# Performance work log

Hardware: AMD Instinct MI355X
Metric: run time of the kernel (lower is better)

## Reference

```python
import math
import jax, jax.numpy as jnp
from jax import lax
import numpy as np

D_MODEL = 1024
BATCH = 2
SEQ = 8192
DEPTH = 4

CTX_LEN = 256
GRID_W = 64
EPS = 1e-6
ROPE_BASE = 10000.0
ROPE_DIM = 32
Q_BLOCK = 128
CHUNK = 64

MLA_HEADS = 4
MLA_Q_RANK = 256
MLA_KV_RANK = 128
MLA_NOPE = 64
MLA_ROPE = ROPE_DIM
MLA_V = 64
MLA_SCALE = (MLA_NOPE + MLA_ROPE) ** -0.5

DIFF_HEADS = 4
DIFF_DK = ROPE_DIM
DIFF_DV = 2 * DIFF_DK
DIFF_SCALE = DIFF_DK ** -0.5

HGRN_HEADS = 8
HGRN_DK = 64
HGRN_DV = 64

MLA_WIDTH = MLA_HEADS * MLA_V
DIFF_WIDTH = DIFF_HEADS * DIFF_DV
HGRN_WIDTH = HGRN_HEADS * HGRN_DV
MIX_WIDTH = MLA_WIDTH + DIFF_WIDTH + HGRN_WIDTH

D_FF = (((8 * D_MODEL + 2) // 3 + 255) // 256) * 256

IN_SIZES = (
    MLA_Q_RANK, MLA_KV_RANK, MLA_ROPE,
    DIFF_HEADS * 2 * DIFF_DK, DIFF_HEADS * 2 * DIFF_DK, DIFF_WIDTH,
    HGRN_HEADS * HGRN_DK, HGRN_HEADS * HGRN_DK, HGRN_HEADS * HGRN_DK,
    HGRN_WIDTH, HGRN_WIDTH,
)
IN_WIDTH = sum(IN_SIZES)
IN_OFFSETS = tuple(int(o) for o in np.cumsum(IN_SIZES)[:-1])


def rms_norm(x, g):
    xf = x.astype(jnp.float32)
    y = xf * lax.rsqrt(jnp.mean(xf * xf, axis=-1, keepdims=True) + EPS)
    return (y * g.astype(jnp.float32)).astype(x.dtype)


def modulate(x, shift, scale):
    return x * (1 + scale) + shift


def heads(a, n_heads):
    b, t, _ = a.shape
    return a.reshape(b, t, n_heads, -1).transpose(0, 2, 1, 3)


def merge_heads(a):
    b, h, t, d = a.shape
    return a.transpose(0, 2, 1, 3).reshape(b, t, h * d)


def axial_rope_tables(rows):
    t = jnp.arange(rows * GRID_W)
    row = (t // GRID_W).astype(jnp.float32)
    col = (t % GRID_W).astype(jnp.float32)
    n_freq = ROPE_DIM // 4
    freqs = ROPE_BASE ** (-jnp.arange(n_freq, dtype=jnp.float32) / n_freq)
    ang_r = row[:, None] * freqs
    ang_c = col[:, None] * freqs
    return (jnp.cos(ang_r), jnp.sin(ang_r), jnp.cos(ang_c), jnp.sin(ang_c))


def rope_1d(x, cos, sin):
    x1, x2 = jnp.split(x, 2, axis=-1)
    cos = cos.astype(x.dtype)
    sin = sin.astype(x.dtype)
    return jnp.concatenate([x1 * cos - x2 * sin, x2 * cos + x1 * sin], axis=-1)


def rope_2d(x, rope):
    cos_r, sin_r, cos_c, sin_c = rope
    x_row, x_col = jnp.split(x, 2, axis=-1)
    return jnp.concatenate([rope_1d(x_row, cos_r, sin_r), rope_1d(x_col, cos_c, sin_c)], axis=-1)


def layer_lower_bounds(raw):
    p = jax.nn.softmax(raw.astype(jnp.float32), axis=0)
    cum = jnp.cumsum(p, axis=0)
    return cum - cum[0:1]


def log_forget(z, lb):
    z = z.astype(jnp.float32)
    return jnp.logaddexp(jnp.log(lb), jnp.log1p(-lb) + jax.nn.log_sigmoid(z))


def sweep_query_blocks(fn, *qs):
    b, h, t = qs[0].shape[:3]
    nb = t // Q_BLOCK
    blocks = tuple(jnp.moveaxis(a.reshape(b, h, nb, Q_BLOCK, a.shape[-1]), 2, 0) for a in qs)
    o = lax.map(lambda xs: fn(*xs), blocks)
    return jnp.moveaxis(o, 0, 2).reshape(b, h, t, o.shape[-1])


def softmax_attention(q, k, v, scale):
    def one(qb):
        s = jnp.einsum('bhqd,bhkd->bhqk', qb, k).astype(jnp.float32) * scale
        p = jax.nn.softmax(s, axis=-1).astype(v.dtype)
        return jnp.einsum('bhqk,bhkd->bhqd', p, v)
    return sweep_query_blocks(one, q)


def differential_attention(q1, q2, k1, k2, v, lam):
    def one(qb1, qb2):
        s1 = jnp.einsum('bhqd,bhkd->bhqk', qb1, k1).astype(jnp.float32) * DIFF_SCALE
        s2 = jnp.einsum('bhqd,bhkd->bhqk', qb2, k2).astype(jnp.float32) * DIFF_SCALE
        p = jax.nn.softmax(s1, axis=-1) - lam * jax.nn.softmax(s2, axis=-1)
        return jnp.einsum('bhqk,bhkd->bhqd', p.astype(v.dtype), v)
    return sweep_query_blocks(one, q1, q2)


def diff_head_out(o, g, lam_init):
    return merge_heads(rms_norm(o, g) * (1 - lam_init))


def gla_chunk_scan(q, k, v, log_f, s0):
    b, h, t, dk = q.shape
    n = t // CHUNK

    def chunks(a):
        return jnp.moveaxis(a.reshape(b, h, n, CHUNK, a.shape[-1]), 2, 0)

    incl = jnp.tril(jnp.ones((CHUNK, CHUNK), dtype=bool))[:, :, None]

    def step(state, xs):
        qc, kc, vc, gc = xs
        cum = jnp.cumsum(gc, axis=2)
        o_inter = jnp.einsum('bhtk,bhkv->bhtv', qc * jnp.exp(cum), state)
        rel = cum[:, :, :, None, :] - cum[:, :, None, :, :]
        decay = jnp.exp(jnp.where(incl, rel, -jnp.inf))
        scores = jnp.einsum('bhtk,bhsk,bhtsk->bhts', qc, kc, decay)
        o_intra = jnp.einsum('bhts,bhsv->bhtv', scores, vc)
        last = cum[:, :, -1, :]
        k_to_end = kc * jnp.exp(last[:, :, None, :] - cum)
        new_state = jnp.exp(last)[..., None] * state + jnp.einsum('bhsk,bhsv->bhkv', k_to_end, vc)
        return new_state, o_inter + o_intra

    final, o = lax.scan(step, s0, (chunks(q), chunks(k), chunks(v), chunks(log_f)))
    o = jnp.moveaxis(o, 0, 2).reshape(b, h, t, v.shape[-1])
    return o, final


def hgrn_bidirectional(f, s0_fwd, s0_bwd):
    q, v = f['hgrn_q'], f['hgrn_v']
    lf_f, lf_b = f['hgrn_lf_fwd'], f['hgrn_lf_bwd']
    o_f, s_f = gla_chunk_scan(q, -jnp.expm1(lf_f), v, lf_f, s0_fwd)
    flip = lambda a: jnp.flip(a, axis=2)
    o_b, s_b = gla_chunk_scan(flip(q), flip(-jnp.expm1(lf_b)), flip(v), flip(lf_b), s0_bwd)
    return o_f + flip(o_b), s_f, s_b


def hgrn_head_out(o, g, gain):
    return merge_heads(rms_norm(o, gain)).astype(g.dtype) * jax.nn.silu(g)


def stream_features(h, lw, rope):
    proj = h @ lw['w_in']
    cq, ckv, kr, dq, dk, dv, hq, hf_fwd, hf_bwd, hi, hg = jnp.split(proj, IN_OFFSETS, axis=-1)
    b, t, _ = h.shape
    q = heads(rms_norm(cq, lw['g_q_norm']) @ lw['w_uq'], MLA_HEADS)
    kv = heads(rms_norm(ckv, lw['g_kv_norm']) @ lw['w_ukv'], MLA_HEADS)
    q_nope, q_rope = jnp.split(q, [MLA_NOPE], axis=-1)
    k_nope, mla_v = jnp.split(kv, [MLA_NOPE], axis=-1)
    k_rope = kr[:, None]
    dq = dq.reshape(b, t, DIFF_HEADS, 2, DIFF_DK).transpose(0, 2, 3, 1, 4)
    dk = dk.reshape(b, t, DIFF_HEADS, 2, DIFF_DK).transpose(0, 2, 3, 1, 4)
    if rope is not None:
        q_rope = rope_2d(q_rope, rope)
        k_rope = rope_2d(k_rope, rope)
        dq = rope_2d(dq, rope)
        dk = rope_2d(dk, rope)
    mla_q = jnp.concatenate([q_nope, q_rope], axis=-1)
    mla_k = jnp.concatenate([k_nope, jnp.broadcast_to(k_rope, (b, MLA_HEADS, t, MLA_ROPE))], axis=-1)
    lf_fwd = heads(log_forget(hf_fwd, lw['lb'][0]), HGRN_HEADS)
    lf_bwd = heads(log_forget(hf_bwd, lw['lb'][1]), HGRN_HEADS)
    return {
        'mla_q': mla_q, 'mla_k': mla_k, 'mla_v': mla_v,
        'diff_q1': dq[:, :, 0], 'diff_q2': dq[:, :, 1],
        'diff_k1': dk[:, :, 0], 'diff_k2': dk[:, :, 1],
        'diff_v': heads(dv, DIFF_HEADS),
        'hgrn_q': heads(jax.nn.silu(hq), HGRN_HEADS).astype(jnp.float32),
        'hgrn_v': heads(hi, HGRN_HEADS).astype(jnp.float32),
        'hgrn_lf_fwd': lf_fwd, 'hgrn_lf_bwd': lf_bwd,
        'hgrn_g': hg,
    }


def token_mixers(fl, fc, lw, lam, lam_init, with_ctx_out):
    cat = lambda a, b_: jnp.concatenate([a, b_], axis=2)
    mla_l = merge_heads(softmax_attention(fl['mla_q'], cat(fc['mla_k'], fl['mla_k']),
                                          cat(fc['mla_v'], fl['mla_v']), MLA_SCALE))
    diff_l = diff_head_out(differential_attention(
        fl['diff_q1'], fl['diff_q2'], cat(fc['diff_k1'], fl['diff_k1']), cat(fc['diff_k2'], fl['diff_k2']),
        cat(fc['diff_v'], fl['diff_v']), lam), lw['g_diff_norm'], lam_init)
    b = fc['hgrn_q'].shape[0]
    zeros = jnp.zeros((b, HGRN_HEADS, HGRN_DK, HGRN_DV), jnp.float32)
    o_c, s_cf, s_cb = hgrn_bidirectional(fc, zeros, zeros)
    o_l, _, _ = hgrn_bidirectional(fl, s_cf, s_cb)
    hgrn_l = hgrn_head_out(o_l, fl['hgrn_g'], lw['g_hgrn_norm'])
    mix_l = jnp.concatenate([mla_l, diff_l, hgrn_l], axis=-1)
    if not with_ctx_out:
        return mix_l, None
    mla_c = merge_heads(softmax_attention(fc['mla_q'], fc['mla_k'], fc['mla_v'], MLA_SCALE))
    diff_c = diff_head_out(differential_attention(
        fc['diff_q1'], fc['diff_q2'], fc['diff_k1'], fc['diff_k2'], fc['diff_v'], lam),
        lw['g_diff_norm'], lam_init)
    hgrn_c = hgrn_head_out(o_c, fc['hgrn_g'], lw['g_hgrn_norm'])
    mix_c = jnp.concatenate([mla_c, diff_c, hgrn_c], axis=-1)
    return mix_l, mix_c


def swiglu(h, w_gate, w_up, w_down):
    return (jax.nn.silu(h @ w_gate) * (h @ w_up)) @ w_down


def setup_inputs(seed: int = 0) -> dict:
    key = jax.random.key(seed)
    ks = jax.random.split(key, 24)
    f32 = jnp.float32

    def nrm(k, shape, scale):
        return jax.random.normal(k, shape, f32) * scale

    def gain(k, shape):
        return 1.0 + 0.05 * jax.random.normal(k, shape, f32)

    return {
        'x': nrm(ks[0], (BATCH, SEQ, D_MODEL), 1.0),
        'c': nrm(ks[1], (BATCH, D_MODEL), 1.0),
        'ctx': nrm(ks[2], (BATCH, CTX_LEN, D_MODEL), 1.0),
        'c_ctx': nrm(ks[3], (D_MODEL,), 1.0),
        'w_ada': nrm(ks[4], (DEPTH, D_MODEL, 6 * D_MODEL), 0.5 * D_MODEL ** -0.5),
        'b_ada': nrm(ks[5], (DEPTH, 6 * D_MODEL), 0.02),
        'g_norm1': gain(ks[6], (DEPTH, D_MODEL)),
        'g_norm2': gain(ks[7], (DEPTH, D_MODEL)),
        'w_in': nrm(ks[8], (DEPTH, D_MODEL, IN_WIDTH), D_MODEL ** -0.5),
        'g_q_norm': gain(ks[9], (DEPTH, MLA_Q_RANK)),
        'w_uq': nrm(ks[10], (DEPTH, MLA_Q_RANK, MLA_HEADS * (MLA_NOPE + MLA_ROPE)), MLA_Q_RANK ** -0.5),
        'g_kv_norm': gain(ks[11], (DEPTH, MLA_KV_RANK)),
        'w_ukv': nrm(ks[12], (DEPTH, MLA_KV_RANK, MLA_HEADS * (MLA_NOPE + MLA_V)), MLA_KV_RANK ** -0.5),
        'diff_lambda': nrm(ks[13], (DEPTH, 4, DIFF_DK), 0.1),
        'g_diff_norm': gain(ks[14], (DEPTH, DIFF_DV)),
        'hgrn_lower_bounds': nrm(ks[15], (DEPTH, 2, HGRN_HEADS * HGRN_DK), 0.1),
        'g_hgrn_norm': gain(ks[16], (DEPTH, HGRN_DV)),
        'w_out': nrm(ks[17], (DEPTH, MIX_WIDTH, D_MODEL), MIX_WIDTH ** -0.5),
        'w_ffn_gate': nrm(ks[18], (DEPTH, D_MODEL, D_FF), D_MODEL ** -0.5),
        'w_ffn_up': nrm(ks[19], (DEPTH, D_MODEL, D_FF), D_MODEL ** -0.5),
        'w_ffn_down': nrm(ks[20], (DEPTH, D_FF, D_MODEL), D_FF ** -0.5),
        'g_final': gain(ks[21], (D_MODEL,)),
    }
# ... rest of the reference not shown
```

## Files before the change

### kernel.hip

```cpp
#include <hip/hip_runtime.h>
#include <hip/hip_cooperative_groups.h>
#include <cstdio>
namespace cg = cooperative_groups;

typedef __attribute__((ext_vector_type(8))) __bf16 bf8;
typedef __attribute__((ext_vector_type(4))) __bf16 bf4;
typedef __attribute__((ext_vector_type(4))) float f4;

#define XCD_BAR_WORDS_C 3456
#define NB 2
#define SEQ 8192
#define CTXL 256
#define PT 8448
#define NTOK 16896
#define DM 1024
#define INW 3744
#define INWP 3840
#define DFF 2816
#define NCH 132
#define LDH 1088
#define LDF 2880
#define LOG2E 1.4426950408889634f
#define EPSN 1e-6f
#define SMEM_BYTES 66064
// ... 170 lines not shown
    red[(kg * 3 + 0) * 32 + col] = a0; red[(kg * 3 + 1) * 32 + col] = a1; red[(kg * 3 + 2) * 32 + col] = a2;
    __syncthreads();
    if (tid < 96) {
      int v = tid >> 5, cc = tid & 31;
      float s = p.b_ada[l * 6144 + n0 + cc];
#pragma unroll
      for (int q = 0; q < 8; ++q) s += red[(q * 3 + v) * 32 + cc];
      p.mod()[(size_t)(l * 3 + v) * 6144 + n0 + cc] = s;
    }
    __syncthreads();
  }
}

__device__ __forceinline__ void conv_tile(const float* __restrict__ src, int K, int N, int kt, int nt, __bf16* __restrict__ dst, int dld, int mode,
                          const float* __restrict__ kscale, char* smem) {
  float* tile = (float*)smem;
  const int tid = tid_();
  __syncthreads();
  {
    int r = tid >> 3, c4 = tid & 7;
#pragma unroll
    for (int i = 0; i < 2; ++i) {
      float4 v = *(const float4*)(src + (size_t)(kt * 64 + r + 32 * i) * N + nt * 32 + c4 * 4);
      float* t = tile + (r + 32 * i) * 33 + c4 * 4;
      t[0] = v.x; t[1] = v.y; t[2] = v.z; t[3] = v.w;
    }
  }
  __syncthreads();
  {
    int nr = tid >> 3, kc = tid & 7;
    int n = nt * 32 + nr;
    int row = n;
    if (mode == 1) row = (n >> 4) * 32 + (n & 15);
    else if (mode == 2) row = (n >> 4) * 32 + 16 + (n & 15);
    bf8 o;
#pragma unroll
    for (int j = 0; j < 8; ++j) {
      float v = tile[(kc * 8 + j) * 33 + nr];
      if (kscale) v *= kscale[kt * 64 + kc * 8 + j];
      o[j] = (__bf16)v;
    }
    *(bf8*)(dst + (size_t)row * dld + kt * 64 + kc * 8) = o;
  }
}

__device__ __forceinline__ void conv_item(const Params& p, int l, int it, char* smem) {
  const float* src; int K, N, ntn, mode = 0, dld; __bf16* dst; const float* ks = nullptr;
  if (it < 1872) { src = p.w_in + (size_t)l * DM * INW; K = DM; N = INW; ntn = 117; dst = p.wt_in(); dld = LDH; }
  else if (it < 1920) { it -= 1872; src = p.w_uq + (size_t)l * 256 * 384; K = 256; N = 384; ntn = 12; dst = p.wt_uq(); dld = 256; ks = p.g_q_norm + l * 256; }
  else if (it < 1952) { it -= 1920; src = p.w_ukv + (size_t)l * 128 * 512; K = 128; N = 512; ntn = 16; dst = p.wt_ukv(); dld = 128; ks = p.g_kv_norm + l * 128; }
  else if (it < 2464) { it -= 1952; src = p.w_out + (size_t)l * DM * DM; K = DM; N = DM; ntn = 32; dst = p.wt_out(); dld = LDH; }
  else if (it < 3872) { it -= 2464; src = p.w_gate + (size_t)l * DM * DFF; K = DM; N = DFF; ntn = 88; dst = p.wt_gu(); mode = 1; dld = LDH; }
  else if (it < 5280) { it -= 3872; src = p.w_up + (size_t)l * DM * DFF; K = DM; N = DFF; ntn = 88; dst = p.wt_gu(); mode = 2; dld = LDH; }
  else { it -= 5280; src = p.w_down + (size_t)l * DFF * DM; K = DFF; N = DM; ntn = 32; dst = p.wt_down(); dld = LDF; }
  conv_tile(src, K, N, it / ntn, it % ntn, dst, dld, mode, ks, smem);
}

__device__ __forceinline__ void norm_item(const Params& p, int l, int which, int item) {
  const int lane = tid_() & 63, wave = tid_() >> 6;
  const int tok0 = item * 16 + wave * 4;
  const int b = tok0 / PT, pp = tok0 - b * PT;
  const int v = pp < CTXL ? 2 : b;
  const float* g = (which ? p.g_norm2 : p.g_norm1) + l * DM;
  const float* md = p.mod() + (size_t)(l * 3 + v) * 6144 + (which ? 3072 : 0);
  f4 a[4], sh[4];
#pragma unroll
  for (int i = 0; i < 4; ++i) {
    int k = i * 256 + lane * 4;
    f4 gg = *(const f4*)(g + k), sc = *(const f4*)(md + 1024 + k);
    sh[i] = *(const f4*)(md + k);
    a[i] = gg * (1.f + sc);
  }
  f4 xv[4][4];
#pragma unroll
  for (int r = 0; r < 4; ++r) {
    const float* xr = xrow(p, tok0 + r);
#pragma unroll
    for (int i = 0; i < 4; ++i) xv[r][i] = *(const f4*)(xr + i * 256 + lane * 4);
  }
#pragma unroll
  for (int r = 0; r < 4; ++r) {
    float ss = 0.f;
#pragma unroll
    for (int i = 0; i < 4; ++i)
      ss += xv[r][i][0] * xv[r][i][0] + xv[r][i][1] * xv[r][i][1] + xv[r][i][2] * xv[r][i][2] + xv[r][i][3] * xv[r][i][3];
    ss = wave_sum(ss);
    float rstd = rsqrtf(ss * (1.f / DM) + EPSN);
#pragma unroll
    for (int i = 0; i < 4; ++i) {
      f4 h = xv[r][i] * rstd * a[i] + sh[i];
      bf4 o; o[0] = (__bf16)h[0]; o[1] = (__bf16)h[1]; o[2] = (__bf16)h[2]; o[3] = (__bf16)h[3];
      *(bf4*)(p.hb() + (size_t)(tok0 + r) * LDH + i * 256 + lane * 4) = o;
    }
  }
}

__device__ __forceinline__ void final_norm_item(const Params& p, int item) {
  const int lane = tid_() & 63, wave = tid_() >> 6;
  const int row0 = item * 16 + wave * 4;
  f4 g[4];
#pragma unroll
  for (int i = 0; i < 4; ++i) g[i] = *(const f4*)(p.g_final + i * 256 + lane * 4);
  f4 xv[4][4];
#pragma unroll
  for (int r = 0; r < 4; ++r)
#pragma unroll
    for (int i = 0; i < 4; ++i) xv[r][i] = *(const f4*)(p.out + (size_t)(row0 + r) * DM + i * 256 + lane * 4);
#pragma unroll
  for (int r = 0; r < 4; ++r) {
    float ss = 0.f;
#pragma unroll
    for (int i = 0; i < 4; ++i)
      ss += xv[r][i][0] * xv[r][i][0] + xv[r][i][1] * xv[r][i][1] + xv[r][i][2] * xv[r][i][2] + xv[r][i][3] * xv[r][i][3];
    ss = wave_sum(ss);
    float rstd = rsqrtf(ss * (1.f / DM) + EPSN);
#pragma unroll
    for (int i = 0; i < 4; ++i) *(f4*)(p.out + (size_t)(row0 + r) * DM + i * 256 + lane * 4) = xv[r][i] * rstd * g[i];
  }
}

#define GLD 72
enum { EPI_IN = 0, EPI_UQ, EPI_UKV, EPI_OUT, EPI_UP, EPI_DOWN, EPI_OUT_AT, EPI_DOWN_AT };

__device__ __forceinline__ f4 rope4(const Params& p, f4 a, int prow, int axis, int r) {
  f4 o;
#pragma unroll
  for (int reg = 0; reg < 4; ++reg) {
    float pv = __uint_as_float(__builtin_amdgcn_update_dpp(0u, __float_as_uint(a[reg]), 0x128, 0xf, 0xf, false));
    int t = prow + reg - CTXL;
    int pos = axis ? (t & 63) : (t >> 6);
    float2 cs = ((const float2*)p.rope())[pos * 8 + (r & 7)];
    o[reg] = (r & 8) ? a[reg] * cs.x + pv * cs.y : a[reg] * cs.x - pv * cs.y;
  }
  return o;
}
__device__ __forceinline__ bf4 pack4(f4 a) {
  bf4 o; o[0] = (__bf16)a[0]; o[1] = (__bf16)a[1]; o[2] = (__bf16)a[2]; o[3] = (__bf16)a[3];
  return o;
}

template <int EPI>
__device__ __forceinline__ void gemm_epilogue(const Params& p, int l, f4 (&acc)[4][4], int m0, int n0, int wm, int wn, int lane,
                                              const float* rowss) {
  const int r = lane & 15, g = lane >> 4;
  const int b = m0 / PT;
  const int pp0 = m0 - b * PT;
  const bool lat = pp0 >= CTXL;
  const int v = lat ? b : 2;
  const float* md = p.mod() + (size_t)(l * 3 + v) * 6144;
  const int prow0 = pp0 + wm * 64 + 4 * g;
  const int tok0 = b * PT + prow0;
  constexpr int STEP = (EPI == EPI_UP) ? 2 : 1;
  if constexpr (EPI == EPI_OUT || EPI == EPI_DOWN) {
    const int prow_t = pp0 + wm * 64 + r;
    float* xb = (lat ? p.out + (size_t)(b * SEQ + prow_t - CTXL) * DM : p.xc() + (size_t)(b * CTXL + prow_t) * DM) + n0 + wn * 64 + 4 * g;
    f4 gt[4], xin[4][4];
#pragma unroll
    for (int ni = 0; ni < 4; ++ni) gt[ni] = *(const f4*)(md + (EPI == EPI_OUT ? 2048 : 5120) + n0 + wn * 64 + ni * 16 + 4 * g);
#pragma unroll
    for (int mi = 0; mi < 4; ++mi)
#pragma unroll
      for (int ni = 0; ni < 4; ++ni) xin[mi][ni] = *(const f4*)(xb + (size_t)(mi * 16) * DM + ni * 16);
#pragma unroll
    for (int mi = 0; mi < 4; ++mi)
#pragma unroll
      for (int ni = 0; ni < 4; ++ni) *(f4*)(xb + (size_t)(mi * 16) * DM + ni * 16) = xin[mi][ni] + gt[ni] * acc[mi][ni];
    return;
  }
  float tla[4] = {0.f, 0.f, 0.f, 0.f}, tl1[4] = {0.f, 0.f, 0.f, 0.f};
  if constexpr (EPI == EPI_IN) {
#pragma unroll
    for (int ni = 0; ni < 4; ++ni) {
      const int c0 = n0 + wn * 64 + ni * 16;
      if (c0 >= 1696 && c0 < 2720) {
        const int dir = c0 >= 2208;
        const int n1 = c0 + r - (dir ? 2208 : 1696);
        tla[ni] = p.llb()[(l * 2 + dir) * 512 + n1];
        tl1[ni] = p.l1mlb()[(l * 2 + dir) * 512 + n1];
      }
    }
  }
#pragma unroll 1
  for (int ni = 0; ni < 4; ni += STEP) {
    const int col0 = n0 + wn * 64 + ni * 16;
    const int col = col0 + r;
    if constexpr (EPI == EPI_IN) {
      if (col0 < 384) {
        __bf16* dst = col0 < 256 ? p.cq() + col : p.ckv() + (col - 256);
        const int ld = col0 < 256 ? 256 : 128;
#pragma unroll
        for (int mi = 0; mi < 4; ++mi)
#pragma unroll
          for (int q = 0; q < 4; ++q) dst[(size_t)(tok0 + mi * 16 + q) * ld] = (__bf16)acc[mi][0][q];
      } else if (col0 < 416) {
        f4 v[4];
#pragma unroll
        for (int mi = 0; mi < 4; ++mi) {
          v[mi] = acc[mi][0];
          if (lat) v[mi] = rope4(p, v[mi], prow0 + mi * 16, (col0 - 384) >> 4, r);
        }
#pragma unroll
        for (int mi = 0; mi < 4; ++mi)
#pragma unroll
          for (int h = 0; h < 4; ++h)
#pragma unroll
            for (int q = 0; q < 4; ++q) p.km()[((size_t)(b * 4 + h) * PT + prow0 + mi * 16 + q) * 96 + 64 + col - 384] = (__bf16)v[mi][q];
      } else if (col0 < 928) {
        const bool isq = col0 < 672;
        const int n1 = col - (isq ? 416 : 672);
        const int head = n1 >> 6, map = (n1 >> 5) & 1, d = n1 & 31;
        __bf16* dst = (isq ? p.qd() : p.kd()) + ((size_t)((b * 4 + head) * 2 + map) * PT) * 32 + d;
        const float sc = isq ? 0.17677669529663687f * LOG2E : 1.f;
        f4 v[4];
#pragma unroll
        for (int mi = 0; mi < 4; ++mi) {
          v[mi] = acc[mi][0];
          if (lat) v[mi] = rope4(p, v[mi], prow0 + mi * 16, (n1 >> 4) & 1, r);
        }
#pragma unroll
        for (int mi = 0; mi < 4; ++mi)
#pragma unroll
          for (int q = 0; q < 4; ++q) dst[(size_t)(prow0 + mi * 16 + q) * 32] = (__bf16)(v[mi][q] * sc);
      } else if (col0 < 1184 || (col0 >= 2720 && col0 < 3232)) {
        const bool isd = col0 < 1184;
        const int n1 = col - (isd ? 928 : 2720);
        __bf16* dst = isd ? p.vdt() + ((size_t)(b * 4 + (n1 >> 6)) * 64 + (n1 & 63)) * PT
                          : p.hvt() + ((size_t)(b * 8 + (n1 >> 6)) * 64 + (n1 & 63)) * PT;
#pragma unroll
        for (int mi = 0; mi < 4; ++mi) *(bf4*)(dst + prow0 + mi * 16) = pack4(acc[mi][0]);
      } else if (col0 < 1696 || (col0 >= 3232 && col0 < INW)) {
        const bool ish = col0 < 1696;
        __bf16* dst = ish ? p.hq() + (col - 1184) : p.hg() + (col - 3232);
#pragma unroll
        for (int mi = 0; mi < 4; ++mi)
#pragma unroll
          for (int q = 0; q < 4; ++q) dst[(size_t)(tok0 + mi * 16 + q) * 512] = (__bf16)silu_f(acc[mi][0][q]);
      } else if (col0 < 2720) {
        const int dir = col0 >= 2208;
        const int n1 = col - (dir ? 2208 : 1696);
        const float la = tla[0], l1m = tl1[0];
        float* dst = p.lf() + (size_t)dir * NTOK * 512 + n1;
#pragma unroll
        for (int mi = 0; mi < 4; ++mi)
#pragma unroll
          for (int q = 0; q < 4; ++q) dst[(size_t)(tok0 + mi * 16 + q) * 512] = log_forget(acc[mi][0][q], la, l1m);
      }
    } else if constexpr (EPI == EPI_UQ) {
      const int head = col0 / 96, d0 = col0 - head * 96;
      const float sc = 0.10206207261596577f * LOG2E;
      __bf16* dst = p.qm() + ((size_t)(b * 4 + head) * PT) * 96 + d0 + r;
      f4 v[4];
#pragma unroll
      for (int mi = 0; mi < 4; ++mi) {
        f4 a = acc[mi][0];
#pragma unroll
        for (int q = 0; q < 4; ++q) a[q] *= rsqrtf(rowss[wm * 64 + mi * 16 + 4 * g + q] * (1.f / 256.f) + EPSN);
        if (d0 >= 64 && lat) a = rope4(p, a, prow0 + mi * 16, (d0 - 64) >> 4, r);
        v[mi] = a;
      }
#pragma unroll
      for (int mi = 0; mi < 4; ++mi)
#pragma unroll
        for (int q = 0; q < 4; ++q) dst[(size_t)(prow0 + mi * 16 + q) * 96] = (__bf16)(v[mi][q] * sc);
    } else if constexpr (EPI == EPI_UKV) {
      const int head = col >> 7, d = col & 127;
#pragma unroll
      for (int mi = 0; mi < 4; ++mi) {
        f4 a = acc[mi][0];
        const int prow = prow0 + mi * 16;
#pragma unroll
        for (int q = 0; q < 4; ++q) a[q] *= rsqrtf(rowss[wm * 64 + mi * 16 + 4 * g + q] * (1.f / 128.f) + EPSN);
        if ((col0 & 127) < 64) {
#pragma unroll
          for (int q = 0; q < 4; ++q) p.km()[((size_t)(b * 4 + head) * PT + prow + q) * 96 + d] = (__bf16)a[q];
        } else {
          *(bf4*)(p.vmt() + ((size_t)(b * 4 + head) * 64 + d - 64) * PT + prow) = pack4(a);
        }
      }
    } else if constexpr (EPI == EPI_OUT || EPI == EPI_DOWN) {
    } else if constexpr (EPI == EPI_OUT_AT || EPI == EPI_DOWN_AT) {
      const float gt = md[(EPI == EPI_OUT_AT ? 2048 : 5120) + col];
      float* xb = (lat ? p.out + (size_t)(b * SEQ + prow0 - CTXL) * DM : p.xc() + (size_t)(b * CTXL + prow0) * DM) + col;
#pragma unroll
      for (int mi = 0; mi < 4; ++mi)
#pragma unroll
        for (int q = 0; q < 4; ++q) atomicAdd(xb + (size_t)(mi * 16 + q) * DM, gt * acc[mi][0][q]);
    } else if constexpr (EPI == EPI_UP) {
      const int n = (col0 >> 5) * 16 + r;
#pragma unroll
      for (int mi = 0; mi < 4; ++mi)
#pragma unroll
        for (int q = 0; q < 4; ++q)
          p.act()[(size_t)(tok0 + mi * 16 + q) * LDF + n] = (__bf16)(silu_f(acc[mi][0][q]) * acc[mi][1][q]);
    }
#pragma unroll
    for (int mi = 0; mi < 4; ++mi) {
      if constexpr (STEP == 1) { acc[mi][0] = acc[mi][1]; acc[mi][1] = acc[mi][2]; acc[mi][2] = acc[mi][3]; }
      else { acc[mi][0] = acc[mi][2]; acc[mi][1] = acc[mi][3]; }
    }
    tla[0] = tla[1]; tla[1] = tla[2]; tla[2] = tla[3]; tl1[0] = tl1[1]; tl1[1] = tl1[2]; tl1[2] = tl1[3];
  }
}

#define RAW_BARRIER() do { asm volatile("s_waitcnt lgkmcnt(0)" ::: "memory"); __builtin_amdgcn_s_barrier(); } while (0)

template <int EPI, bool ROWSS>
__device__ __forceinline__ void gemm_tile(const Params& p, int l, const __bf16* __restrict__ A, int lda, const __bf16* __restrict__ Bt, int ldb, int K,
                          int m0, int n0, char* smem, bool pre = false, bool has_next = false, int m0n = 0, int n0n = 0) {
  __bf16* S0 = (__bf16*)smem;
  float* rowss = (float*)(smem + 65536);
  const int tid = tid_(), lane = tid & 63, wave = tid >> 6;
  const int wm = wave >> 1, wn = wave & 1, r = lane & 15, g = lane >> 4;
  f4 acc[4][4];
#pragma unroll
  for (int i = 0; i < 4; ++i)
#pragma unroll
    for (int j = 0; j < 4; ++j) acc[i][j] = f4{0.f, 0.f, 0.f, 0.f};
  if constexpr (ROWSS) {
    const int row = tid >> 1, half = tid & 1;
    const __bf16* rp = A + (size_t)(m0 + row) * lda + half * (K >> 1);
    float sq = 0.f;
    for (int c = 0; c < (K >> 4); ++c) {
      bf8 v = *(const bf8*)(rp + c * 8);
#pragma unroll
      for (int j = 0; j < 8; ++j) { float f = (float)v[j]; sq += f * f; }
    }
    sq += __shfl_xor(sq, 1);
    __syncthreads();
    if (!half) rowss[row] = sq;
  }
  const int lrow = lane >> 3;
  const int sz = (lane >> 4);
  const __bf16* gaw[4]; const __bf16* gbw[4];
#pragma unroll
  for (int i = 0; i < 4; ++i) {
    const int rg = wave + 4 * i;
    const int row = rg * 8 + lrow;
    const int cl = (lane & 7) ^ (((rg & 1) * 4 + sz) & 7);
    gaw[i] = A + (size_t)(m0 + row) * lda + cl * 8;
    gbw[i] = Bt + (size_t)(n0 + row) * ldb + cl * 8;
  }
  const int aoff = (wm * 64 + r) * 64, boff = 8192 + (wn * 64 + r) * 64;
  const int sw = r >> 1;
  const int KT = K / 64;
  if (!pre) {
    __syncthreads();
#pragma unroll
    for (int i = 0; i < 4; ++i) {
      __builtin_amdgcn_global_load_lds((const unsigned*)(gaw[i]), (unsigned*)(S0 + (wave + 4 * i) * 512), 16, 0, 0);
      __builtin_amdgcn_global_load_lds((const unsigned*)(gbw[i]), (unsigned*)(S0 + 8192 + (wave + 4 * i) * 512), 16, 0, 0);
    }
  }
  asm volatile("s_waitcnt vmcnt(0)" ::: "memory");
  RAW_BARRIER();
  for (int kt = 0; kt < KT; ++kt) {
    const __bf16* Sc = S0 + (kt & 1) * 16384;
    __bf16* Sn = S0 + ((kt + 1) & 1) * 16384;
    if (kt + 1 < KT) {
#pragma unroll
      for (int i = 0; i < 4; ++i) {
        __builtin_amdgcn_global_load_lds((const unsigned*)(gaw[i] + (kt + 1) * 64), (unsigned*)(Sn + (wave + 4 * i) * 512), 16, 0, 0);
        __builtin_amdgcn_global_load_lds((const unsigned*)(gbw[i] + (kt + 1) * 64), (unsigned*)(Sn + 8192 + (wave + 4 * i) * 512), 16, 0, 0);
      }
    }
#pragma unroll
    for (int ks = 0; ks < 2; ++ks) {
      bf8 af[4], bfr[4];
      const int ch = ((ks * 4 + g) ^ sw) * 8;
#pragma unroll
      for (int i = 0; i < 4; ++i) {
        af[i] = *(const bf8*)(Sc + aoff + i * 1024 + ch);
        bfr[i] = *(const bf8*)(Sc + boff + i * 1024 + ch);
      }
#pragma unroll
      for (int i = 0; i < 4; ++i)
#pragma unroll
        for (int j = 0; j < 4; ++j) {
          if constexpr (EPI == EPI_OUT || EPI == EPI_DOWN) acc[i][j] = mfma16(bfr[j], af[i], acc[i][j]);
          else acc[i][j] = mfma16(af[i], bfr[j], acc[i][j]);
        }
    }
    asm volatile("s_waitcnt vmcnt(0)" ::: "memory");
    RAW_BARRIER();
  }
  if (has_next) {
#pragma unroll
    for (int i = 0; i < 4; ++i) {
      const int rg = wave + 4 * i;
      const int row = rg * 8 + lrow;
      const int cl = (lane & 7) ^ (((rg & 1) * 4 + sz) & 7);
      __builtin_amdgcn_global_load_lds((const unsigned*)(A + (size_t)(m0n + row) * lda + cl * 8), (unsigned*)(S0 + rg * 512), 16, 0, 0);
      __builtin_amdgcn_global_load_lds((const unsigned*)(Bt + (size_t)(n0n + row) * ldb + cl * 8), (unsigned*)(S0 + 8192 + rg * 512), 16, 0, 0);
    }
  }
  gemm_epilogue<EPI>(p, l, acc, m0, n0, wm, wn, lane, rowss);
}

__device__ __forceinline__ int mtile_count(int l) { return l < 3 ? 132 : 128; }
__device__ __forceinline__ int mtile_index(int l, int i) { return l < 3 ? i : (i >> 6) * 66 + 2 + (i & 63); }

__device__ __forceinline__ bool gemm_pick(int step, int bid, int G, int MT, int NT, int W, int& mt, int& nt) {
  const int C = G >> 3;
  const int L = (step * 8 + (bid & 7)) * C + (bid >> 3);
  if (L >= MT * NT) return false;
  const int s = L / (W * MT), rem = L - s * W * MT;
  mt = rem / W; nt = s * W + (rem - mt * W);
  return true;
}

template <int DQK, int NMAP>
__device__ __forceinline__ void attn_item(const Params& p, int l, const __bf16* __restrict__ Q, const __bf16* __restrict__ Kp,
                          const __bf16* __restrict__ Vt, int b, int h, int q0, int nkeys, char* smem) {
  constexpr int KLD = DQK + 8;
  constexpr int KCH = DQK / 8;
  constexpr int NKC = NMAP * 64 * KCH / 256;
  constexpr int NKS = DQK / 32;
  __bf16* Ks = (__bf16*)smem;
  __bf16* Vs = Ks + NMAP * 64 * KLD;
  const int tid = tid_(), lane = tid & 63, wave = tid >> 6, r = lane & 15, g = lane >> 4;
  const __bf16* Qb = Q + (size_t)((b * 4 + h) * NMAP) * PT * DQK;
  const __bf16* Kb = Kp + (size_t)((b * 4 + h) * NMAP) * PT * DQK;
  const __bf16* Vb = Vt + (size_t)((b * 4 + h) * 64) * PT;

  bf8 qf[NMAP][2][NKS];
#pragma unroll
  for (int mp = 0; mp < NMAP; ++mp)
#pragma unroll
    for (int qt = 0; qt < 2; ++qt)
#pragma unroll
      for (int ks = 0; ks < NKS; ++ks)
        qf[mp][qt][ks] = *(const bf8*)(Qb + ((size_t)mp * PT + q0 + wave * 32 + qt * 16 + r) * DQK + ks * 32 + g * 8);

  f4 o[NMAP][2][4];
  float mrun[NMAP][2], lsum[NMAP][2];
  f4 negm[NMAP][2];
#pragma unroll
  for (int mp = 0; mp < NMAP; ++mp)
#pragma unroll
    for (int qt = 0; qt < 2; ++qt) {
      mrun[mp][qt] = 0.f; lsum[mp][qt] = 0.f; negm[mp][qt] = f4{0.f, 0.f, 0.f, 0.f};
#pragma unroll
      for (int d = 0; d < 4; ++d) o[mp][qt][d] = f4{0.f, 0.f, 0.f, 0.f};
    }

  int koff_g[NKC], koff_s[NKC];
#pragma unroll
  for (int i = 0; i < NKC; ++i) {
    int c = tid + 256 * i;
    int mp = c / (64 * KCH), rem = c - mp * 64 * KCH;
    int row = rem / KCH, kc = rem - row * KCH;
    koff_g[i] = (mp * PT + row) * DQK + kc * 8;
    koff_s[i] = (mp * 64 + row) * KLD + kc * 8;
  }
  bf8 rk[NKC], rv[2];
  const int nkb = nkeys / 64;
#pragma unroll
  for (int i = 0; i < NKC; ++i) rk[i] = *(const bf8*)(Kb + koff_g[i]);
#pragma unroll
  for (int i = 0; i < 2; ++i) rv[i] = *(const bf8*)(Vb + (size_t)((tid >> 3) + 32 * i) * PT + (tid & 7) * 8);

  for (int kb = 0; kb < nkb; ++kb) {
    __syncthreads();
#pragma unroll
    for (int i = 0; i < NKC; ++i) *(bf8*)(Ks + koff_s[i]) = rk[i];
#pragma unroll
    for (int i = 0; i < 2; ++i) *(bf8*)(Vs + ((tid >> 3) + 32 * i) * 72 + (tid & 7) * 8) = rv[i];
    __syncthreads();
    if (kb + 1 < nkb) {
#pragma unroll
      for (int i = 0; i < NKC; ++i) rk[i] = *(const bf8*)(Kb + koff_g[i] + (size_t)(kb + 1) * 64 * DQK);
#pragma unroll
      for (int i = 0; i < 2; ++i) rv[i] = *(const bf8*)(Vb + (size_t)((tid >> 3) + 32 * i) * PT + (kb + 1) * 64 + (tid & 7) * 8);
    }
    f4 s[NMAP][2][2][2];
    __builtin_amdgcn_s_setprio(1);
#pragma unroll
    for (int mp = 0; mp < NMAP; ++mp)
#pragma unroll
      for (int m = 0; m < 2; ++m)
#pragma unroll
        for (int tp = 0; tp < 2; ++tp) {
          f4 s0 = negm[mp][0], s1 = negm[mp][1];
          const int krow = 32 * m + 8 * (r >> 2) + 4 * tp + (r & 3);
#pragma unroll
          for (int ks = 0; ks < NKS; ++ks) {
            bf8 kf = *(const bf8*)(Ks + (mp * 64 + krow) * KLD + ks * 32 + g * 8);
            s0 = mfma16(kf, qf[mp][0][ks], s0);
            s1 = mfma16(kf, qf[mp][1][ks], s1);
          }
          s[mp][0][m][tp] = s0; s[mp][1][m][tp] = s1;
        }
    __builtin_amdgcn_s_setprio(0);
    bf8 pf[NMAP][2][2];
#pragma unroll
    for (int mp = 0; mp < NMAP; ++mp)
#pragma unroll
      for (int qt = 0; qt < 2; ++qt) {
        float ps = 0.f;
#pragma unroll
        for (int m = 0; m < 2; ++m) {
          bf8 pk;
#pragma unroll
          for (int tp = 0; tp < 2; ++tp)
#pragma unroll
            for (int q = 0; q < 4; ++q) {
              float e = __builtin_amdgcn_exp2f(s[mp][qt][m][tp][q]);
              ps += e;
              pk[tp * 4 + q] = (__bf16)e;
            }
          pf[mp][qt][m] = pk;
        }
        const bool hi = __builtin_amdgcn_ballot_w64(!(ps < 65536.f)) != 0ull;
        const bool lo = __builtin_amdgcn_ballot_w64(ps > 0.f || lsum[mp][qt] > 0.f) == 0ull;
        if (hi || lo) {
          float bm = -INFINITY;
#pragma unroll
          for (int m = 0; m < 2; ++m)
#pragma unroll
            for (int tp = 0; tp < 2; ++tp)
#pragma unroll
              for (int q = 0; q < 4; ++q) bm = fmaxf(bm, s[mp][qt][m][tp][q]);
          bm = rows_max(bm);
          const float sh = lo ? bm : fmaxf(bm, 0.f);
          const float alpha = lo ? 1.f : __builtin_amdgcn_exp2f(-sh);
          mrun[mp][qt] += sh;
          const float nm = -mrun[mp][qt];
          negm[mp][qt] = f4{nm, nm, nm, nm};
          lsum[mp][qt] *= alpha;
#pragma unroll
          for (int d = 0; d < 4; ++d) o[mp][qt][d] *= alpha;
          ps = 0.f;
#pragma unroll
          for (int m = 0; m < 2; ++m) {
// ... 189 lines not shown
    const float* lfp = p.lf() + ((size_t)dir * NTOK + tok0 + part * 16) * 512 + h * 64 + k;
#pragma unroll
    for (int i = 0; i < 16; ++i) lfv[i] = lfp[(size_t)i * 512];
    float run = 0.f;
    if (dir == 0) {
#pragma unroll
      for (int i = 0; i < 16; ++i) { run += lfv[i]; cl[i] = run; }
    } else {
#pragma unroll
      for (int i = 15; i >= 0; --i) { run += lfv[i]; cl[i] = run; }
    }
    __syncthreads();
    ptot[part * 64 + k] = run;
#pragma unroll
    for (int i = 0; i < 16; ++i) kS[(part * 16 + i) * 72 + k] = (__bf16)((1.f - __expf(lfv[i])));
    {
      const __bf16* sp = p.st() + (((size_t)bh * 2 + dir) * NCH + c) * 4096;
#pragma unroll
      for (int i = 0; i < 2; ++i) {
        int row = (tid >> 3) + 32 * i;
        *(bf8*)(stS + row * 72 + (tid & 7) * 8) = *(const bf8*)(sp + row * 64 + (tid & 7) * 8);
      }
    }
    __syncthreads();
    float off = 0.f;
#pragma unroll
    for (int q = 0; q < 4; ++q) {
      float tt = ptot[q * 64 + k];
      if (dir == 0 ? (q < part) : (q > part)) off += tt;
    }
#pragma unroll
    for (int i = 0; i < 16; ++i) cumS[(part * 16 + i) * 68 + k] = cl[i] + off;
    __syncthreads();
    float cs[2][8];
    bf8 qtf[2], qhf[2];
#pragma unroll
    for (int ks = 0; ks < 2; ++ks) {
      const int dk0 = ks * 32 + 8 * g;
      bf8 qv = *(const bf8*)(qS + t * 72 + dk0);
#pragma unroll
      for (int j = 0; j < 8; ++j) {
        float cst;
        if (dir == 0) cst = wave > 0 ? cumS[(16 * wave - 1) * 68 + dk0 + j] : 0.f;
        else cst = wave < 3 ? cumS[(16 * wave + 16) * 68 + dk0 + j] : 0.f;
        cs[ks][j] = cst;
        float cv = cumS[t * 68 + dk0 + j];
        float qf_ = (float)qv[j];
        qtf[ks][j] = (__bf16)(qf_ * __expf(cv - cst));
        qhf[ks][j] = (__bf16)(qf_ * __expf(cv));
      }
    }
#pragma unroll
    for (int m = 0; m < 2; ++m) {
      const bool need = dir == 0 ? (m <= (wave >> 1)) : (m >= (wave >> 1));
      if (need) {
        bf8 pf;
#pragma unroll
        for (int tp = 0; tp < 2; ++tp) {
          const int srow = 32 * m + 8 * (r >> 2) + 4 * tp + (r & 3);
          f4 sc = f4{0.f, 0.f, 0.f, 0.f};
#pragma unroll
          for (int ks = 0; ks < 2; ++ks) {
            const int dk0 = ks * 32 + 8 * g;
            bf8 kv = *(const bf8*)(kS + srow * 72 + dk0);
            bf8 ktf;
#pragma unroll
            for (int j = 0; j < 8; ++j) {
              float ex = fminf(cs[ks][j] - cumS[srow * 68 + dk0 + j], 80.f);
              ktf[j] = (__bf16)((float)kv[j] * __expf(ex));
            }
            sc = mfma16(ktf, qtf[ks], sc);
          }
#pragma unroll
          for (int q = 0; q < 4; ++q) {
            const int s = 32 * m + 8 * g + 4 * tp + q;
            const bool keep = dir == 0 ? (s <= t) : (s >= t);
            pf[tp * 4 + q] = keep ? (__bf16)sc[q] : (__bf16)0.f;
          }
        }
#pragma unroll
        for (int d = 0; d < 4; ++d) {
          bf8 vf = *(const bf8*)(vT + (d * 16 + r) * 72 + 32 * m + 8 * g);
          o[d] = mfma16(vf, pf, o[d]);
        }
      }
    }
#pragma unroll
    for (int d = 0; d < 4; ++d)
#pragma unroll
      for (int ks = 0; ks < 2; ++ks) {
        bf8 sf = *(const bf8*)(stS + (d * 16 + r) * 72 + ks * 32 + 8 * g);
        o[d] = mfma16(sf, qhf[ks], o[d]);
      }
  }
  float ss = 0.f;
#pragma unroll
  for (int d = 0; d < 4; ++d) ss += o[d][0] * o[d][0] + o[d][1] * o[d][1] + o[d][2] * o[d][2] + o[d][3] * o[d][3];
  ss = rows_sum(ss);
  const float rs = rsqrtf(ss * (1.f / 64.f) + EPSN);
  f4 gn[4]; bf4 gate[4];
#pragma unroll
  for (int d = 0; d < 4; ++d) {
    gn[d] = *(const f4*)(p.g_hgrn_norm + l * 64 + d * 16 + 4 * g);
    gate[d] = *(const bf4*)(p.hg() + (size_t)(tok0 + t) * 512 + h * 64 + d * 16 + 4 * g);
  }
#pragma unroll
  for (int d = 0; d < 4; ++d) {
    f4 res;
#pragma unroll
    for (int q = 0; q < 4; ++q) res[q] = o[d][q] * rs * gn[d][q] * (float)gate[d][q];
    *(bf4*)(p.mix() + (size_t)(tok0 + t) * LDH + 512 + h * 64 + d * 16 + 4 * g) = pack4(res);
  }
}

#define NPHASE 38
#ifndef ONLY
#define ONLY -1
#endif
#define PHEN(x) (ONLY < 0 || ONLY == (x))
__device__ __forceinline__ void run_phase(const Params& p, int ph, char* smem) {
  const int bid = bid_(), G = gridDim.x;
  if (ph == 0) { if (PHEN(100)) phase0(p, smem); return; }
  if (ph == NPHASE - 1) {
    for (int it = bid; it < NB * SEQ / 16; it += G) final_norm_item(p, it);
    return;
  }
  const int l = (ph - 1) / 9, sp = (ph - 1) % 9;
  const int nmt = mtile_count(l);
  switch (sp) {
    case 0: if (PHEN(0)) {
      for (int i = bid * 256 + tid_(); i < (INWP - INW) * DM / 8; i += G * 256) {
        bf8 z;
#pragma unroll
        for (int j = 0; j < 8; ++j) z[j] = (__bf16)0.f;
        *(bf8*)(p.wt_in() + (size_t)(INW + (i >> 7)) * LDH + (size_t)(i & 127) * 8) = z;
      }
      for (int it = bid; it < 1056 + 6688; it += G) {
        if (it < 1056) norm_item(p, l, 0, it);
        else conv_item(p, l, it - 1056, smem);
      }
    } break;
    case 1: if (PHEN(1)) {
      {
        int mt, nt, mtn = 0, ntn = 0;
        bool have = gemm_pick(0, bid, G, 132, 30, 10, mt, nt), pre = false;
        for (int st = 0; have; ++st) {
          const bool hn = gemm_pick(st + 1, bid, G, 132, 30, 10, mtn, ntn);
          gemm_tile<EPI_IN, false>(p, l, p.hb(), LDH, p.wt_in(), LDH, DM, mt * 128, nt * 128, smem, pre, hn, mtn * 128, ntn * 128);
          pre = hn; have = hn; mt = mtn; nt = ntn;
        }
      }
    } break;
    case 2: if (PHEN(2)) {
      for (int it = bid; it < 396 + 528 + 2112; it += G) {
        if (it < 396) gemm_tile<EPI_UQ, true>(p, l, p.cq(), 256, p.wt_uq(), 256, 256, (it / 3) * 128, (it % 3) * 128, smem);
        else if (it < 924) { int j = it - 396; gemm_tile<EPI_UKV, true>(p, l, p.ckv(), 128, p.wt_ukv(), 128, 128, (j / 4) * 128, (j % 4) * 128, smem); }
        else hgrn1_item(p, it - 924, smem);
      }
    } break;
    case 3: if (PHEN(3)) {
      const int natt = l < 3 ? 528 : 512;
      const int total = 512 + natt, K = (total + G - 1) / G;
      const bool flip = (bid >> 3) & 1;
      for (int kk = 0; kk < K; ++kk) {
        const int k = flip ? (kk + 1 == K ? 0 : kk + 1) : kk;
        const int it = bid + k * G;
        if (it >= total) continue;
        if (it < 512) hgrn2_item(p, it);
        else attn_dispatch<32, 2>(p, l, it - 512, p.qd(), p.kd(), p.vdt(), smem);
      }
    } break;
    case 4: if (PHEN(4)) {
      const int natt = l < 3 ? 528 : 512;
      const int total = natt + 2112, K = (total + G - 1) / G;
      const bool flip = (bid >> 3) & 1;
      for (int kk = 0; kk < K; ++kk) {
        const int k = flip ? (kk + 1 == K ? 0 : kk + 1) : kk;
        const int it = bid + k * G;
        if (it >= total) continue;
        if (it < natt) attn_dispatch<96, 1>(p, l, it, p.qm(), p.km(), p.vmt(), smem);
        else {
          int j = it - natt;
          if (l == 3 && (j % NCH) < 4) continue;
          hgrn3_item(p, l, j, smem);
        }
      }
    } break;
    case 5: if (PHEN(5)) {
      {
        int mt, nt, mtn = 0, ntn = 0;
        bool have = gemm_pick(0, bid, G, 128, 8, 8, mt, nt), pre = false;
        for (int st = 0; have; ++st) {
          const bool hn = gemm_pick(st + 1, bid, G, 128, 8, 8, mtn, ntn);
          gemm_tile<EPI_OUT, false>(p, l, p.mix(), LDH, p.wt_out(), LDH, DM, mtile_index(3, mt) * 128, nt * 128, smem, pre, hn,
                                    mtile_index(3, mtn) * 128, ntn * 128);
          pre = hn; have = hn; mt = mtn; nt = ntn;
        }
      }
      if (l < 3) {
        for (int u = bid; u < 32 * 8; u += G) {
          const int tile = u >> 3, sp = u & 7;
          const int cm = tile >> 3, nt = tile & 7;
          const int mt = (cm >> 1) * 66 + (cm & 1);
          gemm_tile<EPI_OUT_AT, false>(p, l, p.mix() + sp * 128, LDH, p.wt_out() + sp * 128, LDH, 128, mt * 128, nt * 128, smem);
        }
      }
    } break;
    case 6: if (PHEN(6)) {
      for (int it = bid; it < 1056; it += G) norm_item(p, l, 1, it);
    } break;
    case 7: if (PHEN(7)) {
      {
        int mt, nt, mtn = 0, ntn = 0;
        bool have = gemm_pick(0, bid, G, nmt, 44, 11, mt, nt), pre = false;
        for (int st = 0; have; ++st) {
          const bool hn = gemm_pick(st + 1, bid, G, nmt, 44, 11, mtn, ntn);
          gemm_tile<EPI_UP, false>(p, l, p.hb(), LDH, p.wt_gu(), LDH, DM, mtile_index(l, mt) * 128, nt * 128, smem, pre, hn,
                                   mtile_index(l, mtn) * 128, ntn * 128);
          pre = hn; have = hn; mt = mtn; nt = ntn;
        }
      }
    } break;
    case 8: if (PHEN(8)) {
      {
        int mt, nt, mtn = 0, ntn = 0;
        bool have = gemm_pick(0, bid, G, 128, 8, 8, mt, nt), pre = false;
        for (int st = 0; have; ++st) {
          const bool hn = gemm_pick(st + 1, bid, G, 128, 8, 8, mtn, ntn);
          gemm_tile<EPI_DOWN, false>(p, l, p.act(), LDF, p.wt_down(), LDF, DFF, mtile_index(3, mt) * 128, nt * 128, smem, pre, hn,
                                     mtile_index(3, mtn) * 128, ntn * 128);
          pre = hn; have = hn; mt = mtn; nt = ntn;
        }
      }
      if (l < 3) {
        for (int u = bid; u < 32 * 11; u += G) {
          const int tile = u / 11, sp = u - tile * 11;
          const int cm = tile >> 3, nt = tile & 7;
          const int mt = (cm >> 1) * 66 + (cm & 1);
          gemm_tile<EPI_DOWN_AT, false>(p, l, p.act() + sp * 256, LDF, p.wt_down() + sp * 256, LDF, 256, mt * 128, nt * 128, smem);
        }
      }
    } break;
  }
}

#define XB_TMO      128
#define XB_XCNT(j)  (256  + 64 * (j))
#define XB_XSUB(j)  (1280 + 64 * (j))
#define XB_XGEN(j)  (2304 + 64 * (j))
#define XB_TOP      3328
#define XB_TOPGEN   3392
#define XCD_BAR_WORDS 3456
#define XB_SPIN_CAP (1u << 22)
#define LAS __attribute__((address_space(3)))

__device__ __forceinline__ unsigned xb_ld(unsigned* p)              { return __hip_atomic_load(p, __ATOMIC_RELAXED, __HIP_MEMORY_SCOPE_AGENT); }
__device__ __forceinline__ unsigned xb_add(unsigned* p, unsigned v) { return __hip_atomic_fetch_add(p, v, __ATOMIC_RELAXED, __HIP_MEMORY_SCOPE_AGENT); }
__device__ __forceinline__ unsigned xb_xcc_id() { return (unsigned)__builtin_amdgcn_s_getreg((3 << 11) | 20) & 0xFu; }
#define XB_SPIN(cond, bar) do { unsigned _sp = 0; while (cond) { __builtin_amdgcn_s_sleep(1); \
    if ((++_sp & 255u) == 0u) { if (xb_ld(&(bar)[XB_TMO])) break; if (_sp > XB_SPIN_CAP) { atomicAdd(&(bar)[XB_TMO], 1u); break; } } } } while (0)

struct XcdBarrier {
    unsigned* bar; unsigned x;
    volatile LAS unsigned* st;
};

__device__ __forceinline__ XcdBarrier xcd_barrier_post(unsigned* bar, volatile LAS unsigned* st) {
    XcdBarrier b; b.bar = bar; b.x = xb_xcc_id(); b.st = st;
    if (threadIdx.x == 0) (void)xb_add(&bar[XB_XCNT(b.x)], 1u);
    return b;
}
__device__ __forceinline__ void xcd_barrier_complete(unsigned* bar, unsigned x, unsigned& nloc, unsigned& nx) {
    const unsigned G = gridDim.x * gridDim.y * gridDim.z;
    unsigned sum, cnt, mine, sp = 0u;
    for (;;) {
        sum = 0u; cnt = 0u; mine = 0u;
#pragma unroll
        for (unsigned j = 0; j < 16; ++j) { const unsigned c = xb_ld(&bar[XB_XCNT(j)]); sum += c; cnt += (c > 0u) ? 1u : 0u; mine = (j == x) ? c : mine; }
        if (sum == G) break;
        __builtin_amdgcn_s_sleep(1);
        if ((++sp & 255u) == 0u) { if (xb_ld(&bar[XB_TMO])) break; if (sp > XB_SPIN_CAP) { atomicAdd(&bar[XB_TMO], 1u); break; } }
    }
    nloc = mine > 0u ? mine : 1u; nx = cnt > 0u ? cnt : 1u;
}

__device__ __forceinline__ void xcd_barrier(const XcdBarrier& b) {
    asm volatile("s_waitcnt vmcnt(0)" ::: "memory");
    __syncthreads();
    if (threadIdx.x == 0) {
        unsigned* bar = b.bar;
        __builtin_amdgcn_s_waitcnt(0);
        unsigned nloc = b.st[0], nx = b.st[1];
        if (nloc == 0u) { xcd_barrier_complete(bar, b.x, nloc, nx); b.st[0] = nloc; b.st[1] = nx; }
        const unsigned old = xb_add(&bar[XB_XSUB(b.x)], 1u);
        const unsigned gen = old / nloc;
        if (old + 1u == (gen + 1u) * nloc) {
            __builtin_amdgcn_fence(__ATOMIC_RELEASE, "agent");
            asm volatile("s_waitcnt vmcnt(0)" ::: "memory");
            const unsigned og = xb_add(&bar[XB_TOP], 1u);
            const unsigned tg = og / nx;
            if (og + 1u == (tg + 1u) * nx) xb_add(&bar[XB_TOPGEN], 1u);
            else XB_SPIN(xb_ld(&bar[XB_TOPGEN]) == tg, bar);
            __builtin_amdgcn_fence(__ATOMIC_ACQUIRE, "agent");
            xb_add(&bar[XB_XGEN(b.x)], 1u);
            asm volatile("s_waitcnt vmcnt(0)" ::: "memory");
        } else {
            XB_SPIN(xb_ld(&bar[XB_XGEN(b.x)]) == gen, bar);
            __builtin_amdgcn_fence(__ATOMIC_ACQUIRE, "agent");
            asm volatile("s_waitcnt vmcnt(0)" ::: "memory");
        }
    }
    __syncthreads();
}


__device__ __forceinline__ void grid_barrier(unsigned* cnt, unsigned target) {
  asm volatile("s_waitcnt vmcnt(0)" ::: "memory");
  __syncthreads();
  if (tid_() == 0) {
    __builtin_amdgcn_fence(__ATOMIC_RELEASE, "agent");
    asm volatile("s_waitcnt vmcnt(0)" ::: "memory");
    __hip_atomic_fetch_add(cnt, 1u, __ATOMIC_RELAXED, __HIP_MEMORY_SCOPE_AGENT);
    unsigned spins = 0;
    while (__hip_atomic_load(cnt, __ATOMIC_RELAXED, __HIP_MEMORY_SCOPE_AGENT) < target) {
      __builtin_amdgcn_s_sleep(2);
      if (++spins > (1u << 24)) break;
    }
    __builtin_amdgcn_fence(__ATOMIC_ACQUIRE, "agent");
    asm volatile("s_waitcnt vmcnt(0)" ::: "memory");
  }
  __syncthreads();
}

__global__ void __launch_bounds__(256, 2) hybrid_megakernel(Params p, int ph0, int ph1) {
  __shared__ __attribute__((aligned(16))) char smem[SMEM_BYTES];
  cg::grid_group grid = cg::this_grid();
  volatile LAS unsigned* xst = (volatile LAS unsigned*)(smem + 66048);
  if (__builtin_amdgcn_workitem_id_x() == 0) { xst[0] = 0u; xst[1] = 0u; }
// ... 45 lines not shown
```

Measured before the change: 5.893 ms.

## Rebalance phases: move diff-attention into phase 2, MLA attention into phase 3

Moves the differential-attention work items from phase 3 into phase 2, where they run alongside the UQ/UKV GEMMs and HGRN stage-1 items. MLA attention moves from phase 4 into phase 3 next to HGRN stage 2, leaving phase 4 with only HGRN stage-3 items. The aim is to balance load across the grid-synchronised phases and shorten the critical path. It also changes the OUT/DOWN GEMM MFMA operand order to the standard form and rewrites that epilogue to scalar strided accesses, which may reduce memory coalescing for the residual update.

```diff
diff --git a/kernel.hip b/kernel.hip
--- a/kernel.hip
+++ b/kernel.hip
@@ -346,19 +346,23 @@
   const int tok0 = b * PT + prow0;
   constexpr int STEP = (EPI == EPI_UP) ? 2 : 1;
   if constexpr (EPI == EPI_OUT || EPI == EPI_DOWN) {
-    const int prow_t = pp0 + wm * 64 + r;
-    float* xb = (lat ? p.out + (size_t)(b * SEQ + prow_t - CTXL) * DM : p.xc() + (size_t)(b * CTXL + prow_t) * DM) + n0 + wn * 64 + 4 * g;
-    f4 gt[4], xin[4][4];
-#pragma unroll
-    for (int ni = 0; ni < 4; ++ni) gt[ni] = *(const f4*)(md + (EPI == EPI_OUT ? 2048 : 5120) + n0 + wn * 64 + ni * 16 + 4 * g);
+    float* xb = (lat ? p.out + (size_t)(b * SEQ + prow0 - CTXL) * DM : p.xc() + (size_t)(b * CTXL + prow0) * DM) + n0 + wn * 64 + r;
+    float gt[4];
+    f4 xin[4][4];
+#pragma unroll
+    for (int ni = 0; ni < 4; ++ni) gt[ni] = md[(EPI == EPI_OUT ? 2048 : 5120) + n0 + wn * 64 + ni * 16 + r];
 #pragma unroll
     for (int mi = 0; mi < 4; ++mi)
 #pragma unroll
-      for (int ni = 0; ni < 4; ++ni) xin[mi][ni] = *(const f4*)(xb + (size_t)(mi * 16) * DM + ni * 16);
+      for (int ni = 0; ni < 4; ++ni)
+#pragma unroll
+        for (int q = 0; q < 4; ++q) xin[mi][ni][q] = xb[(size_t)(mi * 16 + q) * DM + ni * 16];
 #pragma unroll
     for (int mi = 0; mi < 4; ++mi)
 #pragma unroll
-      for (int ni = 0; ni < 4; ++ni) *(f4*)(xb + (size_t)(mi * 16) * DM + ni * 16) = xin[mi][ni] + gt[ni] * acc[mi][ni];
+      for (int ni = 0; ni < 4; ++ni)
+#pragma unroll
+        for (int q = 0; q < 4; ++q) xb[(size_t)(mi * 16 + q) * DM + ni * 16] = xin[mi][ni][q] + gt[ni] * acc[mi][ni][q];
     return;
   }
   float tla[4] = {0.f, 0.f, 0.f, 0.f}, tl1[4] = {0.f, 0.f, 0.f, 0.f};
@@ -569,10 +573,7 @@
 #pragma unroll
       for (int i = 0; i < 4; ++i)
 #pragma unroll
-        for (int j = 0; j < 4; ++j) {
-          if constexpr (EPI == EPI_OUT || EPI == EPI_DOWN) acc[i][j] = mfma16(bfr[j], af[i], acc[i][j]);
-          else acc[i][j] = mfma16(af[i], bfr[j], acc[i][j]);
-        }
+        for (int j = 0; j < 4; ++j) acc[i][j] = mfma16(af[i], bfr[j], acc[i][j]);
     }
     asm volatile("s_waitcnt vmcnt(0)" ::: "memory");
     RAW_BARRIER();
@@ -1068,7 +1069,15 @@
       }
     } break;
     case 2: if (PHEN(2)) {
-      for (int it = bid; it < 396 + 528 + 2112; it += G) {
+      const int natt = l < 3 ? 528 : 512;
+      const int total = natt + 396 + 528 + 2112, K = (total + G - 1) / G;
+      const bool flip = (bid >> 3) & 1;
+      for (int kk = 0; kk < K; ++kk) {
+        const int k = flip ? (kk + 1 == K ? 0 : kk + 1) : kk;
+        const int it0 = bid + k * G;
+        if (it0 >= total) continue;
+        if (it0 < natt) { attn_dispatch<32, 2>(p, l, it0, p.qd(), p.kd(), p.vdt(), smem); continue; }
+        const int it = it0 - natt;
         if (it < 396) gemm_tile<EPI_UQ, true>(p, l, p.cq(), 256, p.wt_uq(), 256, 256, (it / 3) * 128, (it % 3) * 128, smem);
         else if (it < 924) { int j = it - 396; gemm_tile<EPI_UKV, true>(p, l, p.ckv(), 128, p.wt_ukv(), 128, 128, (j / 4) * 128, (j % 4) * 128, smem); }
         else hgrn1_item(p, it - 924, smem);
@@ -1083,23 +1092,13 @@
         const int it = bid + k * G;
         if (it >= total) continue;
         if (it < 512) hgrn2_item(p, it);
-        else attn_dispatch<32, 2>(p, l, it - 512, p.qd(), p.kd(), p.vdt(), smem);
+        else attn_dispatch<96, 1>(p, l, it - 512, p.qm(), p.km(), p.vmt(), smem);
       }
     } break;
     case 4: if (PHEN(4)) {
-      const int natt = l < 3 ? 528 : 512;
-      const int total = natt + 2112, K = (total + G - 1) / G;
-      const bool flip = (bid >> 3) & 1;
-      for (int kk = 0; kk < K; ++kk) {
-        const int k = flip ? (kk + 1 == K ? 0 : kk + 1) : kk;
-        const int it = bid + k * G;
-        if (it >= total) continue;
-        if (it < natt) attn_dispatch<96, 1>(p, l, it, p.qm(), p.km(), p.vmt(), smem);
-        else {
-          int j = it - natt;
-          if (l == 3 && (j % NCH) < 4) continue;
-          hgrn3_item(p, l, j, smem);
-        }
+      for (int j = bid; j < 2112; j += G) {
+        if (l == 3 && (j % NCH) < 4) continue;
+        hgrn3_item(p, l, j, smem);
       }
     } break;
     case 5: if (PHEN(5)) {
```

Result: no change. 5.854 ms (-0.7%).
